# Optimization experiments

Measured on AMD Instinct MI355X. Metric: run time of the kernel, lower is better.

The kernel has to match this reference:

```python
import math
import jax, jax.numpy as jnp
from jax import lax

D_MODEL = 1024
BATCH = 4
SEQ = 4096
DEPTH = 4
DEC_BATCH = 4
DEC_SEQ = 8192

CHUNK = 128
EPS = 1e-6
N_BRANCH = 3
BRANCH_DIM = 1024
SSD_HEADS = 16
SSD_HEAD_DIM = 64
SSD_DIM = SSD_HEADS * SSD_HEAD_DIM
SSD_GROUPS = 2
SSD_STATE = 128
SSD_CONV = 4
SSD_CONV_CH = SSD_DIM + 2 * SSD_GROUPS * SSD_STATE
ML_HEADS = 4
ML_QK = 128
ML_V = 256
ML_QK_DIM = ML_HEADS * ML_QK
ML_V_DIM = ML_HEADS * ML_V
RET_HEADS = 4
RET_QK = 128
RET_V = 256
RET_QK_DIM = RET_HEADS * RET_QK
RET_V_DIM = RET_HEADS * RET_V
ROPE_BASE = 10000.0
FFN_DIM = -(-8 * D_MODEL // (3 * 256)) * 256
IN_SIZES = (SSD_DIM, SSD_CONV_CH, 2 * SSD_HEADS,
            ML_QK_DIM, ML_QK_DIM, ML_V_DIM, ML_V_DIM, 4 * ML_HEADS,
            RET_QK_DIM, RET_QK_DIM, RET_V_DIM, RET_V_DIM)
IN_COLS = sum(IN_SIZES)


F32 = jnp.float32


def split_cols(t, sizes):
    out, start = [], 0
    for n in sizes:
        out.append(t[..., start:start + n])
        start += n
    return out


def _flip(t):
    return jnp.flip(t, axis=1)


def rms_norm(x, g):
    xf = x.astype(F32)
    y = xf * lax.rsqrt(jnp.mean(xf * xf, axis=-1, keepdims=True) + EPS)
    return (y * g.astype(F32)).astype(x.dtype)


def head_rms_norm(y, g):
    y = y * lax.rsqrt(jnp.mean(y * y, axis=-1, keepdims=True) + EPS)
    return y.reshape(*y.shape[:-2], -1) * g.astype(F32)


def centred_conv(u, w, b):
    s = u.shape[1]
    left = SSD_CONV // 2
    right = SSD_CONV - 1 - left
    up = jnp.pad(u, ((0, 0), (left, right), (0, 0)))
    out = b
    for t in range(SSD_CONV):
        out = out + up[:, t:t + s] * w[t]
    return out


def rotary(t, pos):
    half = t.shape[-1] // 2
    inv = ROPE_BASE ** (-jnp.arange(half, dtype=F32) / half)
    ang = pos[:, None] * inv
    cos = jnp.cos(ang)[None, :, None, :]
    sin = jnp.sin(ang)[None, :, None, :]
    t1, t2 = t[..., :half], t[..., half:]
    return jnp.concatenate([t1 * cos - t2 * sin, t1 * sin + t2 * cos], axis=-1)


def ssd_scan(x, dt, a, bm, cm):
    bsz, s = x.shape[0], x.shape[1]
    nc = s // CHUNK
    e = SSD_HEADS // SSD_GROUPS
    x = x.reshape(bsz, nc, CHUNK, SSD_GROUPS, e, SSD_HEAD_DIM)
    dt = dt.reshape(bsz, nc, CHUNK, SSD_GROUPS, e)
    bm = bm.reshape(bsz, nc, CHUNK, SSD_GROUPS, SSD_STATE)
    cm = cm.reshape(bsz, nc, CHUNK, SSD_GROUPS, SSD_STATE)
    cs = jnp.cumsum(dt * a.reshape(SSD_GROUPS, e), axis=2)
    xdt = x * dt[..., None]
    tri = jnp.tril(jnp.ones((CHUNK, CHUNK), dtype=bool))[:, :, None, None]
    seg = cs[:, :, :, None] - cs[:, :, None, :]
    decay = jnp.exp(jnp.where(tri, seg, -jnp.inf))
    cb = jnp.einsum('bclgn,bcsgn->bclsg', cm, bm)
    y_diag = jnp.einsum('bclsge,bcsgep->bclgep', cb[..., None] * decay, xdt)
    to_end = jnp.exp(cs[:, :, -1:] - cs)
    states = jnp.einsum('bclgn,bclge,bclgep->bcgepn', bm, to_end, xdt)
    chunk_decay = jnp.exp(cs[:, :, -1])

    def step(h, inp):
        st, dec = inp
        return h * dec[..., None, None] + st, h

    h0 = jnp.zeros((bsz, SSD_GROUPS, e, SSD_HEAD_DIM, SSD_STATE), F32)
    _, prev = lax.scan(step, h0, (jnp.moveaxis(states, 1, 0), jnp.moveaxis(chunk_decay, 1, 0)))
    prev = jnp.moveaxis(prev, 0, 1)
    y_off = jnp.einsum('bclgn,bcgepn,bclge->bclgep', cm, prev, jnp.exp(cs))
    return (y_diag + y_off).reshape(bsz, s, SSD_HEADS, SSD_HEAD_DIM)


def ssd_mixer(z, xbc, dt_raw, conv_w, conv_b, a_log, dt_bias, d_skip, norm_g):
    dtype = z.dtype
    bsz, s = z.shape[0], z.shape[1]
    xbc = jax.nn.silu(centred_conv(xbc.astype(F32), conv_w.astype(F32), conv_b.astype(F32)))
    xs, bm, cm = split_cols(xbc, (SSD_DIM, SSD_GROUPS * SSD_STATE, SSD_GROUPS * SSD_STATE))
    xs = xs.reshape(bsz, s, SSD_HEADS, SSD_HEAD_DIM)
    bm = bm.reshape(bsz, s, SSD_GROUPS, SSD_STATE)
    cm = cm.reshape(bsz, s, SSD_GROUPS, SSD_STATE)
    dt = jax.nn.softplus(dt_raw.astype(F32).reshape(bsz, s, 2, SSD_HEADS) + dt_bias.astype(F32))
    a = -jnp.exp(a_log.astype(F32))
    y_f = ssd_scan(xs, dt[:, :, 0], a[0], bm, cm)
    y_b = _flip(ssd_scan(_flip(xs), _flip(dt[:, :, 1]), a[1], _flip(bm), _flip(cm)))
    y = y_f + y_b + xs * d_skip.astype(F32)[:, None]
    y = y.reshape(bsz, s, SSD_DIM) * jax.nn.silu(z.astype(F32))
    return rms_norm(y, norm_g).astype(dtype)


def mlstm_scan(q, k, v, i_pre, f_pre):
    bsz, s = q.shape[0], q.shape[1]
    nc = s // CHUNK

    def chunks(t):
        return jnp.moveaxis(t.reshape(bsz, nc, CHUNK, *t.shape[2:]), 1, 0)

    tri = jnp.tril(jnp.ones((CHUNK, CHUNK), dtype=bool))[None, :, :, None]

    def step(carry, inp):
        c_st, n_st, m_st = carry
        qq, kk, vv, ii, lf = inp
        bcum = jnp.cumsum(lf, axis=1)
        logd = jnp.where(tri, bcum[:, :, None] - bcum[:, None] + ii[:, None], -jnp.inf)
        inter = bcum + m_st[:, None]
        m_t = jnp.maximum(inter, jnp.max(logd, axis=2))
        w = jnp.exp(logd - m_t[:, :, None])
        w_inter = jnp.exp(inter - m_t)
        scores = jnp.einsum('bthd,bshd->btsh', qq, kk) * w
        num = (jnp.einsum('btsh,bshv->bthv', scores, vv)
               + w_inter[..., None] * jnp.einsum('bthd,bhdv->bthv', qq, c_st))
        den = jnp.sum(scores, axis=2) + w_inter * jnp.einsum('bthd,bhd->bth', qq, n_st)
        h = num / jnp.maximum(jnp.abs(den), jnp.exp(-m_t))[..., None]
        btot = bcum[:, -1]
        log_end = btot[:, None] - bcum + ii
        m_new = jnp.maximum(btot + m_st, jnp.max(log_end, axis=1))
        w_end = jnp.exp(log_end - m_new[:, None])
        dec = jnp.exp(btot + m_st - m_new)
        c_new = dec[..., None, None] * c_st + jnp.einsum('blh,blhd,blhv->bhdv', w_end, kk, vv)
        n_new = dec[..., None] * n_st + jnp.einsum('blh,blhd->bhd', w_end, kk)
        return (c_new, n_new, m_new), h

    carry0 = (jnp.zeros((bsz, ML_HEADS, ML_QK, ML_V), F32),
              jnp.zeros((bsz, ML_HEADS, ML_QK), F32),
              jnp.zeros((bsz, ML_HEADS), F32))
    xs = (chunks(q), chunks(k), chunks(v), chunks(i_pre), chunks(jax.nn.log_sigmoid(f_pre)))
    _, h = lax.scan(step, carry0, xs)
    return jnp.moveaxis(h, 0, 1).reshape(bsz, s, ML_HEADS, ML_V)


def mlstm_mixer(q, k, v, o, gates, gate_bias, norm_g):
    dtype = o.dtype
    bsz, s = q.shape[0], q.shape[1]
    q = q.astype(F32).reshape(bsz, s, ML_HEADS, ML_QK) * (ML_QK ** -0.5)
    k = k.astype(F32).reshape(bsz, s, ML_HEADS, ML_QK)
    v = v.astype(F32).reshape(bsz, s, ML_HEADS, ML_V)
    g = gates.astype(F32).reshape(bsz, s, 4, ML_HEADS) + gate_bias.astype(F32)
    h_f = mlstm_scan(q, k, v, g[:, :, 0], g[:, :, 1])
    h_b = _flip(mlstm_scan(_flip(q), _flip(k), _flip(v), _flip(g[:, :, 2]), _flip(g[:, :, 3])))
    h = head_rms_norm(h_f + h_b, norm_g)
    return (jax.nn.sigmoid(o.astype(F32)) * h).astype(dtype)


def retention_scan(q, k, v, log_gamma, include_diag):
    bsz, s = q.shape[0], q.shape[1]
    nc = s // CHUNK
    qc = q.reshape(bsz, nc, CHUNK, RET_HEADS, RET_QK)
    kc = k.reshape(bsz, nc, CHUNK, RET_HEADS, RET_QK)
    vc = v.reshape(bsz, nc, CHUNK, RET_HEADS, RET_V)
    pos = jnp.arange(CHUNK, dtype=F32)
    dist = pos[:, None] - pos[None, :]
    mask = (dist >= 0) if include_diag else (dist > 0)
    dmat = jnp.where(mask[:, :, None], jnp.exp(jnp.maximum(dist, 0.0)[:, :, None] * log_gamma), 0.0)
    scores = jnp.einsum('bclhd,bcshd->bclsh', qc, kc) * dmat
    y_intra = jnp.einsum('bclsh,bcshv->bclhv', scores, vc)
    zeta = jnp.exp((CHUNK - 1 - pos)[:, None] * log_gamma)
    xi = jnp.exp((pos + 1)[:, None] * log_gamma)
    states = jnp.einsum('bcshd,sh,bcshv->bchdv', kc, zeta, vc)
    chunk_decay = jnp.exp(CHUNK * log_gamma)

    def step(r, st):
        return r * chunk_decay[:, None, None] + st, r

    r0 = jnp.zeros((bsz, RET_HEADS, RET_QK, RET_V), F32)
    _, prev = lax.scan(step, r0, jnp.moveaxis(states, 1, 0))
    prev = jnp.moveaxis(prev, 0, 1)
    y_cross = jnp.einsum('bclhd,bchdv,lh->bclhv', qc, prev, xi)
    return (y_intra + y_cross).reshape(bsz, s, RET_HEADS, RET_V)


def retention_mixer(q, k, v, g, norm_g):
    dtype = g.dtype
    bsz, s = q.shape[0], q.shape[1]
    pos = jnp.arange(s, dtype=F32)
    q = rotary(q.astype(F32).reshape(bsz, s, RET_HEADS, RET_QK), pos)
    k = rotary(k.astype(F32).reshape(bsz, s, RET_HEADS, RET_QK), pos) * (RET_QK ** -0.5)
    v = v.astype(F32).reshape(bsz, s, RET_HEADS, RET_V)
    log_gamma = jnp.log(1.0 - jnp.exp(jnp.linspace(math.log(1.0 / 32.0), math.log(1.0 / 512.0), RET_HEADS, dtype=F32)))
    y = (retention_scan(q, k, v, log_gamma, True)
         + _flip(retention_scan(_flip(q), _flip(k), _flip(v), log_gamma, False)))
    y = head_rms_norm(y, norm_g)
    return (jax.nn.silu(g.astype(F32)) * y).astype(dtype)


def encoder_trunk(x, norm_mix_g, w_in, w_gate, b_gate, conv_w, conv_b, ssd_a_log, ssd_dt_bias,
                  ssd_d, ssd_norm_g, mlstm_gate_bias, mlstm_norm_g, ret_norm_g, w_branch, w_out,
                  norm_ffn_g, w_ffn_gate, w_ffn_up, w_ffn_down, final_norm_g):
    for layer in range(DEPTH):
        u = rms_norm(x, norm_mix_g[layer])
        (ssd_z, ssd_xbc, ssd_dt, ml_q, ml_k, ml_v, ml_o, ml_g,
# ... rest of the reference not shown
```

## Files before the change

kernel.hip:

```cpp
#include <hip/hip_runtime.h>
#include <hip/hip_cooperative_groups.h>
#include <cstdio>
namespace cg = cooperative_groups;
#define LAS __attribute__((address_space(3)))
typedef unsigned short bf16_t;
typedef short bf16x8 __attribute__((ext_vector_type(8)));
typedef float f32x4 __attribute__((ext_vector_type(4)));
typedef float f32x16 __attribute__((ext_vector_type(16)));
typedef unsigned u32x4 __attribute__((ext_vector_type(4)));
typedef unsigned u32x2 __attribute__((ext_vector_type(2)));

constexpr int D = 1024, T = 16384, FF = 2816, NPROJ = 8752, PLD = 8960;
constexpr int C_Z = 0, C_XBC = 1024, C_DT = 2560, C_MLQ = 2592, C_MLK = 3104, C_MLV = 3616, C_MLO = 4640, C_MLG = 5664,
              C_RTQ = 5680, C_RTK = 6192, C_RTV = 6704, C_RTG = 7728;
constexpr float EPS = 1e-6f;

constexpr size_t WS_W1 = 0;
constexpr size_t WS_WG = WS_W1 + (size_t)PLD * 1024 * 2;
constexpr size_t WS_W2 = WS_WG + (size_t)3072 * 1024 * 2;
constexpr size_t WS_W3 = WS_W2 + (size_t)3072 * 1024 * 2;
constexpr size_t WS_W4 = WS_W3 + (size_t)1024 * 3072 * 2;
constexpr size_t WS_W5 = WS_W4 + (size_t)5632 * 1024 * 2;
constexpr size_t WS_XB = WS_W5 + (size_t)1024 * FF * 2;
constexpr size_t WS_SSQ = WS_XB + (size_t)T * 1024 * 2;
constexpr size_t WS_GS = WS_SSQ + (size_t)T * 16 * 4;
constexpr size_t WS_PROJ = WS_GS + (size_t)T * 48 * 4;
constexpr size_t WS_XC = WS_PROJ + (size_t)T * PLD * 2;
constexpr size_t WS_YF = WS_XC + (size_t)T * 1536 * 2;
constexpr size_t WS_YB = WS_YF + (size_t)T * 3072 * 2;
constexpr size_t WS_ACT = WS_YB + (size_t)T * 3072 * 2;
constexpr size_t WS_END = WS_ACT + (size_t)T * 3072 * 2;
constexpr size_t WS_HID = WS_PROJ;
constexpr size_t WS_GATE = WS_ACT;
constexpr int ACT_COL = 1024;
constexpr size_t WS_GATED = WS_YF;
constexpr size_t WS_BAR = WS_END;
constexpr size_t WS_WB = WS_END + 16384;
constexpr size_t WS_DEN = WS_WB + WS_XB;
constexpr size_t WS_TOTAL = WS_DEN + (size_t)2 * 4 * T * 2 * 4;

struct Params {
  const float* in[22];
  float* out;
  unsigned char* ws;
};

__device__ __forceinline__ int opaque_tid() { int t = threadIdx.x; asm volatile("" : "+v"(t)); return t; }
// ... 109 lines not shown
        for (int a = 0; a < 2; ++a)
#pragma unroll
            for (int b = 0; b < 2; ++b)
#pragma unroll
                for (int m = 0; m < 4; ++m)
#pragma unroll
                    for (int n = 0; n < 2; ++n) acc[a][b][m][n] = (f32x4){0.f, 0.f, 0.f, 0.f};
        cur = nxt; cA = nA; cB = nB; ++ui;
    }
    PG8_WAIT_V(0);
    if (wr == 0) PG8_BAR;
    PG8_BAR;
#undef PG8_SA
#undef PG8_SB
#undef PG8_STAGE
#undef PG8_LDA
#undef PG8_LDB
#undef PG8_MMA
#undef PG8_WAIT_V
#undef PG8_WAIT_L
#undef PG8_BAR
#undef PG8_SCHED
}
}
using pg8::Unit;

__device__ __forceinline__ float row_rstd(const float* ssq, int row) {
  const f32x4 a = *(const f32x4*)(ssq + (size_t)row * 4) + *(const f32x4*)(ssq + (size_t)(T + row) * 4) + *(const f32x4*)(ssq + (size_t)(2 * T + row) * 4) + *(const f32x4*)(ssq + (size_t)(3 * T + row) * 4);
  return rsqrtf((a[0] + a[1] + a[2] + a[3]) * (1.0f / 1024.0f) + EPS);
}

struct EpiProj {
  static constexpr bool PERM = true;
  bf16_t* proj; float* gs; const float* ssq;
  __device__ __forceinline__ void operator()(const f32x4 (&acc)[2][2][4][2], const Unit& u, int wr, int wc, int fr, int fq) const {
    const int row0 = u.pm * 256 + wr * 64 + fr, col0 = u.pn * 256 + wc * 32 + 8 * fq;
#pragma unroll
    for (int ai = 0; ai < 2; ++ai) {
      float rs[4];
#pragma unroll
      for (int m = 0; m < 4; ++m) rs[m] = row_rstd(ssq, row0 + ai * 128 + m * 16);
#pragma unroll
      for (int m = 0; m < 4; ++m) {
        const int row = row0 + ai * 128 + m * 16;
#pragma unroll
        for (int bj = 0; bj < 2; ++bj) {
          const int c = col0 + bj * 128;
          f32x4 v0 = acc[ai][bj][m][0] * rs[m], v1 = acc[ai][bj][m][1] * rs[m];
          if (c < NPROJ) { u32x4 w; w.x = cvt_pk_bf16(v0[0], v0[1]); w.y = cvt_pk_bf16(v0[2], v0[3]); w.z = cvt_pk_bf16(v1[0], v1[1]); w.w = cvt_pk_bf16(v1[2], v1[3]);
            *(u32x4*)(proj + (size_t)row * PLD + c) = w; }
          if (c >= C_DT && c < C_DT + 32) { float* q = gs + (size_t)row * 32 + (c - C_DT); *(f32x4*)q = v0; *(f32x4*)(q + 4) = v1; }
          if (c >= C_MLG && c < C_MLG + 16) { float* q = gs + (size_t)T * 32 + (size_t)row * 16 + (c - C_MLG); *(f32x4*)q = v0; *(f32x4*)(q + 4) = v1; }
        }
      }
    }
  }
};
struct EpiGate {
  static constexpr bool PERM = true;
  bf16_t* gate; const float* bias; const float* ssq;
  __device__ __forceinline__ void operator()(const f32x4 (&acc)[2][2][4][2], const Unit& u, int wr, int wc, int fr, int fq) const {
    const int row0 = u.pm * 256 + wr * 64 + fr, col0 = u.pn * 256 + wc * 32 + 8 * fq;
    float rs[2][4]; f32x4 bv[2][2];
#pragma unroll
    for (int bj = 0; bj < 2; ++bj) { bv[bj][0] = *(const f32x4*)(bias + col0 + bj * 128); bv[bj][1] = *(const f32x4*)(bias + col0 + bj * 128 + 4); }
#pragma unroll
    for (int ai = 0; ai < 2; ++ai)
#pragma unroll
      for (int m = 0; m < 4; ++m) rs[ai][m] = row_rstd(ssq, row0 + ai * 128 + m * 16);
#pragma unroll
    for (int ai = 0; ai < 2; ++ai)
#pragma unroll
      for (int m = 0; m < 4; ++m) {
        const int row = row0 + ai * 128 + m * 16;
#pragma unroll
        for (int bj = 0; bj < 2; ++bj) {
          const int c = col0 + bj * 128;
          f32x4 v0 = acc[ai][bj][m][0] * rs[ai][m] + bv[bj][0], v1 = acc[ai][bj][m][1] * rs[ai][m] + bv[bj][1];
#pragma unroll
          for (int j = 0; j < 4; ++j) { v0[j] = sigmoidf_(v0[j]); v1[j] = sigmoidf_(v1[j]); }
          u32x4 w; w.x = cvt_pk_bf16(v0[0], v0[1]); w.y = cvt_pk_bf16(v0[2], v0[3]); w.z = cvt_pk_bf16(v1[0], v1[1]); w.w = cvt_pk_bf16(v1[2], v1[3]);
          *(u32x4*)(gate + (size_t)row * 3072 + c) = w;
        }
      }
  }
// ... 63 lines not shown
          }
        sq += __shfl_xor(sq, 16); sq += __shfl_xor(sq, 32);
        if (fq == 0) ssq[((size_t)u.pn * T + row) * 4 + wc] = sq;
      }
  }
};
struct EpiFfn {
  static constexpr bool PERM = true;
  bf16_t* hid; const float* ssq;
  __device__ __forceinline__ void operator()(const f32x4 (&acc)[2][2][4][2], const Unit& u, int wr, int wc, int fr, int fq) const {
    const int row0 = u.pm * 256 + wr * 64 + fr, hc = u.pn * 128 + wc * 32 + 8 * fq;
    float rs[2][4];
#pragma unroll
    for (int ai = 0; ai < 2; ++ai)
#pragma unroll
      for (int m = 0; m < 4; ++m) rs[ai][m] = row_rstd(ssq, row0 + ai * 128 + m * 16);
#pragma unroll
    for (int ai = 0; ai < 2; ++ai)
#pragma unroll
      for (int m = 0; m < 4; ++m) {
        const int row = row0 + ai * 128 + m * 16; const float r = rs[ai][m];
        f32x4 o0, o1;
#pragma unroll
        for (int j = 0; j < 4; ++j) {
          o0[j] = siluf_(acc[ai][0][m][0][j] * r) * (acc[ai][1][m][0][j] * r);
          o1[j] = siluf_(acc[ai][0][m][1][j] * r) * (acc[ai][1][m][1][j] * r);
        }
        u32x4 w; w.x = cvt_pk_bf16(o0[0], o0[1]); w.y = cvt_pk_bf16(o0[2], o0[3]); w.z = cvt_pk_bf16(o1[0], o1[1]); w.w = cvt_pk_bf16(o1[2], o1[3]);
        *(u32x4*)(hid + (size_t)row * FF + hc) = w;
      }
  }
};

__device__ __forceinline__ void cvt_tile(LAS float* tl, const float* src, int sld, int k0, int n0, int nvalid, const float* scale,
                                         bf16_t* dst, int dld, int r0, int c0, int ncopy) {
  const int tid = opaque_tid();
#pragma unroll
  for (int it = 0; it < 2; ++it) {
    const int k = (tid >> 4) + it * 32, n4 = (tid & 15) * 4;
    f32x4 v = (f32x4){0.f, 0.f, 0.f, 0.f};
    if (n0 + n4 < nvalid) v = __builtin_nontemporal_load((const f32x4*)(src + (size_t)(k0 + k) * sld + n0 + n4));
    const float s = scale ? scale[k0 + k] : 1.f;
    tl[k * 65 + n4 + 0] = v[0] * s; tl[k * 65 + n4 + 1] = v[1] * s; tl[k * 65 + n4 + 2] = v[2] * s; tl[k * 65 + n4 + 3] = v[3] * s;
  }
  __syncthreads();
  const int n = tid >> 3, k8 = (tid & 7) * 8;
  u32x4 w;
  w.x = cvt_pk_bf16(tl[(k8 + 0) * 65 + n], tl[(k8 + 1) * 65 + n]); w.y = cvt_pk_bf16(tl[(k8 + 2) * 65 + n], tl[(k8 + 3) * 65 + n]);
  w.z = cvt_pk_bf16(tl[(k8 + 4) * 65 + n], tl[(k8 + 5) * 65 + n]); w.w = cvt_pk_bf16(tl[(k8 + 6) * 65 + n], tl[(k8 + 7) * 65 + n]);
  for (int cp = 0; cp < ncopy; ++cp) *(u32x4*)(dst + (size_t)(r0 + n) * dld + c0 + cp * 1024 + k8) = w;
  __syncthreads();
}

__device__ void phase_convert(const Params& p, int layer, LAS unsigned char* lds, int parity, int first, int stride) {
  LAS float* tl = (LAS float*)lds;
  const float* gmix = p.in[2] + layer * 1024;
  const float* w_in = p.in[3] + (size_t)layer * 1024 * NPROJ;
  const float* w_gate = p.in[4] + (size_t)layer * 1024 * 3072;
  const float* w_branch = p.in[15] + (size_t)layer * 3 * 1024 * 1024;
  const float* w_out = p.in[16] + (size_t)layer * 1024 * 1024;
  const float* gffn = p.in[17] + layer * 1024;
  const float* w_fg = p.in[18] + (size_t)layer * 1024 * FF;
  const float* w_fu = p.in[19] + (size_t)layer * 1024 * FF;
  const float* w_fd = p.in[20] + (size_t)layer * FF * 1024;
  unsigned char* wb = p.ws + (parity ? WS_WB : 0);
  bf16_t* W1 = (bf16_t*)(wb + WS_W1); bf16_t* WG = (bf16_t*)(wb + WS_WG); bf16_t* W2 = (bf16_t*)(wb + WS_W2);
  bf16_t* W3 = (bf16_t*)(wb + WS_W3); bf16_t* W4 = (bf16_t*)(wb + WS_W4); bf16_t* W5 = (bf16_t*)(wb + WS_W5);
  for (int t = first; t < 6144; t += stride) {
    int i = t;
    const float* src; const float* scale = nullptr; bf16_t* dst; int sld, k0, n0, nvalid, dld, r0, ncopy = 1;
    if (i < 2240) { const int nt = i >> 4; k0 = (i & 15) * 64; n0 = nt * 64; src = w_in; sld = NPROJ; nvalid = NPROJ; scale = gmix; dst = W1; dld = 1024; r0 = n0; }
    else if ((i -= 2240) < 768) { const int nt = i >> 4; k0 = (i & 15) * 64; n0 = nt * 64; src = w_gate; sld = 3072; nvalid = 3072; scale = gmix; dst = WG; dld = 1024; r0 = n0; }
    else if ((i -= 768) < 768) { const int br = i >> 8, j = i & 255, nt = j >> 4; k0 = (j & 15) * 64; n0 = nt * 64; src = w_branch + (size_t)br * 1024 * 1024; sld = 1024; nvalid = 1024; dst = W2; dld = 1024; r0 = br * 1024 + n0; }
    else if ((i -= 768) < 256) { const int nt = i >> 4; k0 = (i & 15) * 64; n0 = nt * 64; src = w_out; sld = 1024; nvalid = 1024; dst = W3; dld = 1024; r0 = n0; }
    else if ((i -= 256) < 1408) { const int nt = i >> 4, pp = nt >> 2, half = (nt >> 1) & 1, sub = nt & 1; k0 = (i & 15) * 64; n0 = pp * 128 + sub * 64; src = half ? w_fu : w_fg; sld = FF; nvalid = FF; scale = gffn; dst = W4; dld = 1024; r0 = pp * 256 + half * 128 + sub * 64; }
    else { i -= 1408; const int nt = i / 44; k0 = (i % 44) * 64; n0 = nt * 64; src = w_fd; sld = 1024; nvalid = 1024; dst = W5; dld = FF; r0 = n0; }
    cvt_tile(tl, src, sld, k0, n0, nvalid, scale, dst, dld, r0, k0, ncopy);
  }
}

__device__ void phase_load_rows(const float* xin, bf16_t* xb, float* ssq) {
  const int tid_ = opaque_tid(); const int lane = tid_ & 63, wid = tid_ >> 6;
  for (int row = blockIdx.x * 8 + wid; row < T; row += gridDim.x * 8) {
    float sq = 0.f;
#pragma unroll
    for (int i = 0; i < 4; ++i) {
      const size_t off = (size_t)row * 1024 + i * 256 + lane * 4;
      const f32x4 v = *(const f32x4*)(xin + off);
      u32x2 w; w.x = cvt_pk_bf16(v[0], v[1]); w.y = cvt_pk_bf16(v[2], v[3]); *(u32x2*)(xb + off) = w;
      sq += (v[0] * v[0] + v[1] * v[1]) + (v[2] * v[2] + v[3] * v[3]);
    }
#pragma unroll
    for (int o = 1; o < 64; o <<= 1) sq += __shfl_xor(sq, o);
    if (lane < 16) ssq[((size_t)(lane >> 2) * T + row) * 4 + (lane & 3)] = lane == 0 ? sq : 0.f;
  }
}
__device__ void phase_final_norm(const bf16_t* xb, float* out, const float* ssq, const float* g) {
  const int tid_ = opaque_tid(); const int lane = tid_ & 63, wid = tid_ >> 6;
  for (int row = blockIdx.x * 8 + wid; row < T; row += gridDim.x * 8) {
    const float rs = row_rstd(ssq, row);
#pragma unroll
    for (int i = 0; i < 4; ++i) {
      const size_t off = (size_t)row * 1024 + i * 256 + lane * 4;
      const u32x2 w = *(const u32x2*)(xb + off); const f32x4 gg = *(const f32x4*)(g + i * 256 + lane * 4);
      const f32x4 v = (f32x4){bflo(w.x), bfhi(w.x), bflo(w.y), bfhi(w.y)};
      *(f32x4*)(out + off) = v * rs * gg;
    }
  }
}

// ... 72 lines not shown
}

template <int BR, bool DEN>
__device__ void mixer_item(const Params& p, LAS unsigned char* lds, int layer, int S, int seq, int dir, int ht) {
  const int tid = opaque_tid(), wid = __builtin_amdgcn_readfirstlane(tid >> 6), lane = tid & 63, rb = wid >> 1, cb = wid & 1;
  const bf16_t* proj = (const bf16_t*)(p.ws + WS_PROJ);
  const bf16_t* xc = (const bf16_t*)(p.ws + WS_XC);
  const float* gs = (const float*)(p.ws + WS_GS);
  bf16_t* yout = (bf16_t*)(p.ws + (dir ? WS_YB : WS_YF));
  LAS float* vC = (LAS float*)(lds + MX_VEC); LAS float* vMu = vC + 128; LAS float* vW = vC + 256; LAS float* vR = vC + 384; LAS float* vCl = vC + 512; LAS float* vVs = vC + 640; LAS float* sc = vC + 896;
  constexpr bool STAB = (BR == 1);
  int hd, vt, ocol;
  if (BR == 0) { hd = ht; vt = 0; ocol = ht * 64; } else if (DEN) { hd = ht; vt = 0; ocol = 0; } else { hd = ht >> 2; vt = ht & 3; ocol = (BR == 1 ? 1024 : 2048) + hd * 256 + vt * 64; }
  float cst_a = 0.f, cst_b = 0.f, cst_c = 0.f;
  if (BR == 0) { cst_a = -expf(p.in[8][layer * 32 + dir * 16 + hd]); cst_b = p.in[9][layer * 32 + dir * 16 + hd]; }
  if (BR == 1) { cst_b = p.in[12][layer * 16 + (2 * dir) * 4 + hd]; cst_c = p.in[12][layer * 16 + (2 * dir + 1) * 4 + hd]; }
  if (BR == 2) { cst_a = logf(1.0f - exp2f(-5.0f - (4.0f / 3.0f) * (float)hd)); }
  const int nc = S / 128;
  const int seqbase = seq * S;
  f32x16 Hacc;
#pragma unroll
  for (int j = 0; j < 16; ++j) Hacc[j] = 0.f;
  float m_st = 0.f;
  { unsigned z0 = 0u; asm volatile("" : "+v"(z0)); const u32x4 zv = (u32x4){z0, z0, z0, z0};
    for (int i = tid; i < 64 * MXP / 16; i += 512) *(LAS u32x4*)(lds + MX_HT + i * 16) = zv;
    if (tid < 16) *(LAS u32x4*)(lds + MX_N + tid * 16) = zv; }

  u32x4 ra[8], rv[2]; float rg[4] = {0.f, 0.f, 0.f, 0.f};
#define MX_ISSUE_LOADS(ci_) do { \
    const int tk_ = seqbase + (ci_) * 128; \
    { \
      _Pragma("unroll") for (int it = 0; it < 4; ++it) { const int id = it * 512 + tid, row = id >> 4, ch = id & 15; \
        if (BR == 1) { const bf16_t* src = proj + (size_t)(tk_ + row) * PLD + hd * 128 + ch * 8; ra[it] = *(const u32x4*)(src + C_MLQ); ra[4 + it] = *(const u32x4*)(src + C_MLK); } \
        else if (BR == 2) { const bf16_t* src = proj + (size_t)(tk_ + row) * PLD + hd * 128 + ch * 8; ra[it] = *(const u32x4*)(src + C_RTQ); ra[4 + it] = *(const u32x4*)(src + C_RTK); } \
        else { const bf16_t* src = xc + (size_t)(tk_ + row) * 1536 + (hd >> 3) * 128 + ch * 8; ra[it] = *(const u32x4*)(src + 1280); ra[4 + it] = *(const u32x4*)(src + 1024); } } \
    } \
    _Pragma("unroll") for (int it = 0; it < 2; ++it) { const int id = it * 512 + tid, row = id >> 3, ch = id & 7; \
      if (DEN) rv[it] = (u32x4){0x3F803F80u, 0x3F803F80u, 0x3F803F80u, 0x3F803F80u}; \
      else if (BR == 0) rv[it] = *(const u32x4*)(xc + (size_t)(tk_ + row) * 1536 + hd * 64 + ch * 8); \
      else rv[it] = *(const u32x4*)(proj + (size_t)(tk_ + row) * PLD + (BR == 1 ? C_MLV : C_RTV) + hd * 256 + vt * 64 + ch * 8); } \
    if (wid == 0 && BR != 2) { const int q0_ = dir ? 127 - 2 * lane : 2 * lane, q1_ = dir ? 126 - 2 * lane : 2 * lane + 1; \
      if (BR == 0) { rg[0] = gs[(size_t)(tk_ + q0_) * 32 + dir * 16 + hd]; rg[1] = gs[(size_t)(tk_ + q1_) * 32 + dir * 16 + hd]; } \
      else { const float* gg = gs + (size_t)T * 32; rg[0] = gg[(size_t)(tk_ + q0_) * 16 + (2 * dir + 1) * 4 + hd]; rg[1] = gg[(size_t)(tk_ + q1_) * 16 + (2 * dir + 1) * 4 + hd]; \
        rg[2] = gg[(size_t)(tk_ + q0_) * 16 + (2 * dir) * 4 + hd]; rg[3] = gg[(size_t)(tk_ + q1_) * 16 + (2 * dir) * 4 + hd]; } } \
  } while (0)
  MX_ISSUE_LOADS(dir ? nc - 1 : 0);

  for (int c = 0; c < nc; ++c) {
    const int ci = dir ? nc - 1 - c : c;
    const int tok0 = seqbase + ci * 128;
    if (wid == 0) {
      const int j0 = 2 * lane, j1 = j0 + 1;
      const int p0 = dir ? 127 - j0 : j0, p1 = dir ? 127 - j1 : j1;
      float l0, l1, b0 = 0.f, b1 = 0.f, d0 = 1.f, d1 = 1.f;
      if (BR == 0) {
        d0 = softplusf_(rg[0] + cst_b); d1 = softplusf_(rg[1] + cst_b);
        l0 = d0 * cst_a; l1 = d1 * cst_a;
      } else if (BR == 1) {
        l0 = -softplusf_(-(rg[0] + cst_c)); l1 = -softplusf_(-(rg[1] + cst_c));
        b0 = rg[2] + cst_b; b1 = rg[3] + cst_b;
      } else { l0 = cst_a; l1 = cst_a; }
      float run = l0 + l1;
#pragma unroll
      for (int o = 1; o < 64; o <<= 1) { const float t = __shfl_up(run, o); if (lane >= o) run += t; }
      const float A1 = run, A0 = run - l1;
      const float A_end = __shfl(A1, 63);
      const float c0 = b0 - A0, c1 = b1 - A1;
// ... 143 lines not shown
__device__ void phase_mixer(const Params& p, LAS unsigned char* lds, int layer, int S, int conv_layer, int conv_parity) {
  const int nseq = T / S, nitems = nseq * 2 * 52;
  for (int it = blockIdx.x; it < nitems; it += gridDim.x) {
    const int ht_ord = it / (nseq * 2), rem = it % (nseq * 2), seq = rem >> 1, dir = rem & 1;
#ifdef ONLY_BR
    mixer_item<ONLY_BR, false>(p, lds, layer, S, seq, dir, ht_ord & 15);
#else
    if (ht_ord < 16) mixer_item<1, false>(p, lds, layer, S, seq, dir, ht_ord);
    else if (ht_ord < 20) mixer_item<1, true>(p, lds, layer, S, seq, dir, ht_ord - 16);
    else if (ht_ord < 36) mixer_item<2, false>(p, lds, layer, S, seq, dir, ht_ord - 20);
    else mixer_item<0, false>(p, lds, layer, S, seq, dir, ht_ord - 36);
#endif
  }
  if (conv_layer >= 0) {
    const int G = gridDim.x, rem = nitems % G, nconv = G - rem;
    if ((int)blockIdx.x >= rem) phase_convert(p, conv_layer, lds, conv_parity, (int)blockIdx.x - rem, nconv);
  }
}

__device__ void phase_post(const Params& p, int layer) {
  const int tid_ = opaque_tid(); const int lane = tid_ & 63, wid = tid_ >> 6;
  const bf16_t* proj = (const bf16_t*)(p.ws + WS_PROJ); const bf16_t* xc = (const bf16_t*)(p.ws + WS_XC);
  const bf16_t* yf = (const bf16_t*)(p.ws + WS_YF); const bf16_t* yb = (const bf16_t*)(p.ws + WS_YB);
  const float* den = (const float*)(p.ws + WS_DEN);
  bf16_t* act = (bf16_t*)(p.ws + WS_PROJ) + ACT_COL;
  const float* dsk = p.in[10] + layer * 16; const float* g_ssd = p.in[11] + layer * 1024; const float* g_ml = p.in[13] + layer * 1024; const float* g_rt = p.in[14] + layer * 1024;
  for (int row = blockIdx.x * 8 + wid; row < T; row += gridDim.x * 8) {
    u32x4 wf[3][2], wb[3][2], wg[3][2], wx[2]; float dn[2][4];
#pragma unroll
    for (int br = 0; br < 3; ++br)
#pragma unroll
      for (int k = 0; k < 2; ++k) {
        const int c = br * 1024 + k * 512 + lane * 8;
        wf[br][k] = __builtin_nontemporal_load((const u32x4*)(yf + (size_t)row * 3072 + c)); wb[br][k] = __builtin_nontemporal_load((const u32x4*)(yb + (size_t)row * 3072 + c));
        const int gcol = (br == 0 ? C_Z : (br == 1 ? C_MLO : C_RTG)) + k * 512 + lane * 8;
        wg[br][k] = __builtin_nontemporal_load((const u32x4*)(proj + (size_t)row * PLD + gcol));
      }
#pragma unroll
    for (int k = 0; k < 2; ++k) {
      wx[k] = *(const u32x4*)(xc + (size_t)row * 1536 + k * 512 + lane * 8);
      const int h = k * 2 + (lane >> 5);
      const float* df = den + (((size_t)(0 * 4 + h) * T) + row) * 2; const float* db = den + (((size_t)(1 * 4 + h) * T) + row) * 2;
      dn[k][0] = df[0]; dn[k][1] = df[1]; dn[k][2] = db[0]; dn[k][3] = db[1];
    }
#pragma unroll
    for (int br = 0; br < 3; ++br) {
      float y[2][8], gt[2][8], sq[2];
#pragma unroll
      for (int k = 0; k < 2; ++k) {
        const unsigned aa[4] = {wf[br][k].x, wf[br][k].y, wf[br][k].z, wf[br][k].w}, bb[4] = {wb[br][k].x, wb[br][k].y, wb[br][k].z, wb[br][k].w}, gg[4] = {wg[br][k].x, wg[br][k].y, wg[br][k].z, wg[br][k].w};
        float nf = 1.f, nb = 1.f;
        if (br == 1) { nf = 1.0f / fmaxf(fabsf(dn[k][0]), dn[k][1]); nb = 1.0f / fmaxf(fabsf(dn[k][2]), dn[k][3]); }
#pragma unroll
        for (int w = 0; w < 4; ++w) {
          y[k][2 * w] = bflo(aa[w]) * nf + bflo(bb[w]) * nb; y[k][2 * w + 1] = bfhi(aa[w]) * nf + bfhi(bb[w]) * nb;
          gt[k][2 * w] = bflo(gg[w]); gt[k][2 * w + 1] = bfhi(gg[w]);
        }
        if (br == 0) {
          const float dd = dsk[k * 8 + (lane >> 3)];
          const unsigned xx[4] = {wx[k].x, wx[k].y, wx[k].z, wx[k].w};
#pragma unroll
          for (int w = 0; w < 4; ++w) { y[k][2 * w] += bflo(xx[w]) * dd; y[k][2 * w + 1] += bfhi(xx[w]) * dd; }
#pragma unroll
          for (int e = 0; e < 8; ++e) y[k][e] *= siluf_(gt[k][e]);
        }
        float q = 0.f;
#pragma unroll
        for (int e = 0; e < 8; ++e) q += y[k][e] * y[k][e];
        q += __shfl_xor(q, 1); q += __shfl_xor(q, 2); q += __shfl_xor(q, 4); q += __shfl_xor(q, 8); q += __shfl_xor(q, 16);
// ... 96 lines not shown
            asm volatile("s_waitcnt vmcnt(0)" ::: "memory");
        } else {
            XB_SPIN(xb_ld(&bar[XB_XGEN(b.x)]) == gen, bar);
            __builtin_amdgcn_fence(__ATOMIC_ACQUIRE, "agent");
            asm volatile("s_waitcnt vmcnt(0)" ::: "memory");
        }
    }
    __syncthreads();
}
#define GSYNC() do { for (int r_ = 0; r_ < REP_SYNC; ++r_) { XcdBarrier xb_; xb_.bar = (unsigned*)(p.ws + WS_BAR); xb_.x = xb_xcc_id(); xb_.st = (volatile LAS unsigned*)(lds + LDS_XB); xcd_barrier(xb_); } } while (0)
__global__ void __launch_bounds__(512, 2) fwd_megakernel(Params p) {
  extern __shared__ __attribute__((aligned(16))) unsigned char smem[];
  LAS unsigned char* lds = (LAS unsigned char*)smem;
  cg::grid_group grid = cg::this_grid();
  if (threadIdx.x < 4) ((LAS unsigned*)(lds + LDS_XB))[threadIdx.x] = 0u;
  __syncthreads();
  (void)xcd_barrier_post((unsigned*)(p.ws + WS_BAR), (volatile LAS unsigned*)(lds + LDS_XB));
  grid.sync();
  const int G = gridDim.x, bid = blockIdx.x;
#define WSP(T_, off) ((T_*)(p.ws + (off)))
  for (int pl = 0; pl < 12; ++pl) {
    int pass = pl >> 2, layer = pl & 3;
    asm volatile("" : "+s"(pass), "+s"(layer));
    const int S = pass == 0 ? 4096 : 8192;
    {
      if (pl == 0) phase_convert(p, 0, lds, 0, (int)blockIdx.x, (int)gridDim.x);
      unsigned char* wcur = p.ws + ((pl & 1) ? WS_WB : 0);
      if (layer == 0) {
        if ((PH_MASK & 2) && pass > 0) phase_final_norm(WSP(bf16_t, WS_XB), p.out + (size_t)(pass - 1) * T * 1024, WSP(float, WS_SSQ), p.in[21]);
        GSYNC();
        if (PH_MASK & 2) phase_load_rows(pass == 0 ? p.in[0] : p.in[1] + (size_t)(pass - 1) * T * 1024, WSP(bf16_t, WS_XB), WSP(float, WS_SSQ));
      }
      GSYNC();
      for (int r_ = 0; r_ < REP_G1; ++r_) if (PH_MASK & 4) { pg8::Gemm g{WSP(bf16_t, WS_XB), (bf16_t*)(wcur + WS_W1), T, PLD, 1024, 1024, 1 << 20, 0}; pg8::StaticOrder so; so.init(T, PLD, G, bid); EpiProj E{WSP(bf16_t, WS_PROJ), WSP(float, WS_GS), WSP(float, WS_SSQ)}; pg8::gemm_phase(lds, g, so, E); }
      GSYNC();
      phase_rope(WSP(bf16_t, WS_PROJ), S);
      for (int r_ = 0; r_ < REP_MISC; ++r_) if (PH_MASK & 8) phase_conv(WSP(bf16_t, WS_PROJ), WSP(bf16_t, WS_XC), p.in[6] + layer * 4 * 1536, p.in[7] + layer * 1536, S);
      GSYNC();
      for (int r_ = 0; r_ < REP_MIX; ++r_) if (PH_MASK & 16) phase_mixer(p, lds, layer, S, pl < 11 ? ((pl + 1) & 3) : -1, (pl + 1) & 1);
      GSYNC();
      for (int ph_ = 0; ph_ < 2; ++ph_) {
        if (((ph_ ^ (bid >> 3)) & 1) != 0) { for (int r_ = 0; r_ < REP_MISC; ++r_) if (PH_MASK & 32) phase_post(p, layer); }
        else { for (int r2_ = 0; r2_ < REP_G2; ++r2_) if (PH_MASK & 64) { pg8::Gemm g{WSP(bf16_t, WS_XB), (bf16_t*)(wcur + WS_WG), T, 3072, 1024, 1024, 1 << 20, 0}; pg8::StaticOrder so; so.init(T, 3072, G, bid); EpiGate E{WSP(bf16_t, WS_GATE), p.in[5] + layer * 3072, WSP(float, WS_SSQ)}; pg8::gemm_phase(lds, g, so, E); } }
      }
      GSYNC();
      if (PH_MASK & 128) { pg8::Gemm g{WSP(bf16_t, WS_PROJ) + ACT_COL, (bf16_t*)(wcur + WS_W2), T, 3072, 1024, PLD, 4, 1024}; pg8::BranchOrder so; so.init(T, G, bid); EpiBranch E{WSP(bf16_t, WS_GATE), WSP(bf16_t, WS_GATED)}; pg8::gemm_phase(lds, g, so, E); }
      GSYNC();
      if (PH_MASK & 256) { pg8::Gemm g{WSP(bf16_t, WS_GATED), (bf16_t*)(wcur + WS_W3), T, 1024, 1024, 1024, 1 << 20, 0}; pg8::StaticOrder so; so.init(T, 1024, G, bid); EpiRes E{WSP(bf16_t, WS_XB), WSP(float, WS_SSQ)}; pg8::gemm_phase(lds, g, so, E); }
      GSYNC();
      for (int r4_ = 0; r4_ < REP_G4; ++r4_) if (PH_MASK & 512) { pg8::Gemm g{WSP(bf16_t, WS_XB), (bf16_t*)(wcur + WS_W4), T, 5632, 1024, 1024, 1 << 20, 0}; pg8::StaticOrder so; so.init(T, 5632, G, bid); EpiFfn E{WSP(bf16_t, WS_HID), WSP(float, WS_SSQ)}; pg8::gemm_phase(lds, g, so, E); }
      GSYNC();
      if (PH_MASK & 1024) { pg8::Gemm g{WSP(bf16_t, WS_HID), (bf16_t*)(wcur + WS_W5), T, 1024, FF, FF, 1 << 20, 0}; pg8::StaticOrder so; so.init(T, 1024, G, bid); EpiRes E{WSP(bf16_t, WS_XB), WSP(float, WS_SSQ)}; pg8::gemm_phase(lds, g, so, E); }
      GSYNC();
    }
  }
  phase_final_norm(WSP(bf16_t, WS_XB), p.out + (size_t)2 * T * 1024, WSP(float, WS_SSQ), p.in[21]);
}

extern "C" void kernel_launch(void* const* d_in, const int* in_sizes, int n_in, void* d_out, int out_size, void* d_ws, size_t ws_size, hipStream_t stream) {
  static int grid_blocks = 0;
  if (!grid_blocks) {
    int dev = 0, cus = 0, per_cu = 0;
    (void)hipGetDevice(&dev);
    (void)hipDeviceGetAttribute(&cus, hipDeviceAttributeMultiprocessorCount, dev);
    if (hipFuncSetAttribute((const void*)fwd_megakernel, hipFuncAttributeMaxDynamicSharedMemorySize, LDS_BYTES) != hipSuccess) fprintf(stderr, "hipFuncSetAttribute failed\n");
    if (hipOccupancyMaxActiveBlocksPerMultiprocessor(&per_cu, (const void*)fwd_megakernel, 512, LDS_BYTES) != hipSuccess || per_cu < 1) { fprintf(stderr, "occupancy query: %d\n", per_cu); per_cu = 1; }
    (void)hipGetLastError();
    grid_blocks = cus * per_cu;
    if (ws_size < WS_TOTAL || n_in != 22) { fprintf(stderr, "kernel_launch: workspace %zu < %zu or n_in %d\n", ws_size, (size_t)WS_TOTAL, n_in); }
// ... 10 lines not shown
```

Baseline: 18.55 ms.

## Fuse rotary embedding into input-projection GEMM epilogue via permuted weight columns

Reorders the columns of the combined input-projection weight during conversion so the retention q/k rotary pairs land in the same 256-column GEMM tile, 128 apart. The projection epilogue then applies the rotary rotation, and the key scaling, directly in registers, which removes the separate phase_rope pass over the projection buffer. The mixer load indexing and the column offsets are updated to match the new layout. It also swaps several nontemporal loads for plain loads. The cost is extra sin/cos work in the epilogue and a more complex column mapping during weight conversion.

```diff
diff --git a/kernel.hip b/kernel.hip
--- a/kernel.hip
+++ b/kernel.hip
@@ -11,8 +11,7 @@
 typedef unsigned u32x2 __attribute__((ext_vector_type(2)));
 
 constexpr int D = 1024, T = 16384, FF = 2816, NPROJ = 8752, PLD = 8960;
-constexpr int C_Z = 0, C_XBC = 1024, C_DT = 2560, C_MLQ = 2592, C_MLK = 3104, C_MLV = 3616, C_MLO = 4640, C_MLG = 5664,
-              C_RTQ = 5680, C_RTK = 6192, C_RTV = 6704, C_RTG = 7728;
+constexpr int C_Z = 0, C_XBC = 1024, C_MLQ = 2560, C_RTQ = 3072, C_RTK = 3584, C_MLK = 4096, C_MLV = 4608, C_MLO = 5632, C_RTV = 6656, C_RTG = 7680, C_DT = 8704, C_MLG = 8736;
 constexpr float EPS = 1e-6f;
 
 constexpr size_t WS_W1 = 0;
@@ -188,9 +187,16 @@
 
 struct EpiProj {
   static constexpr bool PERM = true;
-  bf16_t* proj; float* gs; const float* ssq;
+  bf16_t* proj; float* gs; const float* ssq; int smask;
   __device__ __forceinline__ void operator()(const f32x4 (&acc)[2][2][4][2], const Unit& u, int wr, int wc, int fr, int fq) const {
     const int row0 = u.pm * 256 + wr * 64 + fr, col0 = u.pn * 256 + wc * 32 + 8 * fq;
+    const bool rot = (u.pn >= 12) && (u.pn < 16);
+    float inv[8];
+    if (rot) {
+#pragma unroll
+      for (int e = 0; e < 8; ++e) inv[e] = __builtin_amdgcn_exp2f(-(float)((wc * 32 + 8 * fq + e) & 63) * (13.287712379549449f / 64.0f)) * 0.15915494309189535f;
+    }
+    const float ksc = (u.pn >= 14) ? 0.08838834764831845f : 1.0f;
 #pragma unroll
     for (int ai = 0; ai < 2; ++ai) {
       float rs[4];
@@ -199,14 +205,30 @@
 #pragma unroll
       for (int m = 0; m < 4; ++m) {
         const int row = row0 + ai * 128 + m * 16;
-#pragma unroll
-        for (int bj = 0; bj < 2; ++bj) {
-          const int c = col0 + bj * 128;
-          f32x4 v0 = acc[ai][bj][m][0] * rs[m], v1 = acc[ai][bj][m][1] * rs[m];
-          if (c < NPROJ) { u32x4 w; w.x = cvt_pk_bf16(v0[0], v0[1]); w.y = cvt_pk_bf16(v0[2], v0[3]); w.z = cvt_pk_bf16(v1[0], v1[1]); w.w = cvt_pk_bf16(v1[2], v1[3]);
-            *(u32x4*)(proj + (size_t)row * PLD + c) = w; }
-          if (c >= C_DT && c < C_DT + 32) { float* q = gs + (size_t)row * 32 + (c - C_DT); *(f32x4*)q = v0; *(f32x4*)(q + 4) = v1; }
-          if (c >= C_MLG && c < C_MLG + 16) { float* q = gs + (size_t)T * 32 + (size_t)row * 16 + (c - C_MLG); *(f32x4*)q = v0; *(f32x4*)(q + 4) = v1; }
+        if (rot) {
+          const float pos = (float)(row & smask), sc = rs[m] * ksc;
+          float o1[8], o2[8];
+#pragma unroll
+          for (int e = 0; e < 8; ++e) {
+            float r = pos * inv[e]; r = r - floorf(r);
+            const float sn = __builtin_amdgcn_sinf(r), cs = __builtin_amdgcn_cosf(r);
+            const float t1 = acc[ai][0][m][e >> 2][e & 3] * sc, t2 = acc[ai][1][m][e >> 2][e & 3] * sc;
+            o1[e] = t1 * cs - t2 * sn; o2[e] = t1 * sn + t2 * cs;
+          }
+          u32x4 w1, w2;
+          w1.x = cvt_pk_bf16(o1[0], o1[1]); w1.y = cvt_pk_bf16(o1[2], o1[3]); w1.z = cvt_pk_bf16(o1[4], o1[5]); w1.w = cvt_pk_bf16(o1[6], o1[7]);
+          w2.x = cvt_pk_bf16(o2[0], o2[1]); w2.y = cvt_pk_bf16(o2[2], o2[3]); w2.z = cvt_pk_bf16(o2[4], o2[5]); w2.w = cvt_pk_bf16(o2[6], o2[7]);
+          *(u32x4*)(proj + (size_t)row * PLD + col0) = w1; *(u32x4*)(proj + (size_t)row * PLD + col0 + 128) = w2;
+        } else {
+#pragma unroll
+          for (int bj = 0; bj < 2; ++bj) {
+            const int c = col0 + bj * 128;
+            f32x4 v0 = acc[ai][bj][m][0] * rs[m], v1 = acc[ai][bj][m][1] * rs[m];
+            if (c < NPROJ) { u32x4 w; w.x = cvt_pk_bf16(v0[0], v0[1]); w.y = cvt_pk_bf16(v0[2], v0[3]); w.z = cvt_pk_bf16(v1[0], v1[1]); w.w = cvt_pk_bf16(v1[2], v1[3]);
+              *(u32x4*)(proj + (size_t)row * PLD + c) = w; }
+            if (c >= C_DT && c < C_DT + 32) { float* q = gs + (size_t)row * 32 + (c - C_DT); *(f32x4*)q = v0; *(f32x4*)(q + 4) = v1; }
+            if (c >= C_MLG && c < C_MLG + 16) { float* q = gs + (size_t)T * 32 + (size_t)row * 16 + (c - C_MLG); *(f32x4*)q = v0; *(f32x4*)(q + 4) = v1; }
+          }
         }
       }
     }
@@ -336,14 +358,29 @@
   }
 };
 
+__device__ __forceinline__ int map_w1(int r) {
+  if (r < 2560) return r;
+  if (r < 3072) return r + 32;
+  if (r < 4096) { const int isk = r >= 3584, q = r - (isk ? 3584 : 3072), t = q >> 8, w = q & 255, head = 2 * t + ((w >> 6) & 1), half = w >> 7, i = w & 63;
+                  return (isk ? 6192 : 5680) + head * 128 + half * 64 + i; }
+  if (r < 4608) return r - 4096 + 3104;
+  if (r < 5632) return r - 4608 + 3616;
+  if (r < 6656) return r - 5632 + 4640;
+  if (r < 7680) return r - 6656 + 6704;
+  if (r < 8704) return r - 7680 + 7728;
+  if (r < 8736) return r - 8704 + 2560;
+  if (r < 8752) return r - 8736 + 5664;
+  return -1;
+}
 __device__ __forceinline__ void cvt_tile(LAS float* tl, const float* src, int sld, int k0, int n0, int nvalid, const float* scale,
-                                         bf16_t* dst, int dld, int r0, int c0, int ncopy) {
+                                         bf16_t* dst, int dld, int r0, int c0, int ncopy, bool w1map) {
   const int tid = opaque_tid();
 #pragma unroll
   for (int it = 0; it < 2; ++it) {
     const int k = (tid >> 4) + it * 32, n4 = (tid & 15) * 4;
     f32x4 v = (f32x4){0.f, 0.f, 0.f, 0.f};
-    if (n0 + n4 < nvalid) v = __builtin_nontemporal_load((const f32x4*)(src + (size_t)(k0 + k) * sld + n0 + n4));
+    const int sc_ = w1map ? map_w1(n0 + n4) : (n0 + n4 < nvalid ? n0 + n4 : -1);
+    if (sc_ >= 0) v = *(const f32x4*)(src + (size_t)(k0 + k) * sld + sc_);
     const float s = scale ? scale[k0 + k] : 1.f;
     tl[k * 65 + n4 + 0] = v[0] * s; tl[k * 65 + n4 + 1] = v[1] * s; tl[k * 65 + n4 + 2] = v[2] * s; tl[k * 65 + n4 + 3] = v[3] * s;
   }
@@ -379,7 +416,7 @@
     else if ((i -= 768) < 256) { const int nt = i >> 4; k0 = (i & 15) * 64; n0 = nt * 64; src = w_out; sld = 1024; nvalid = 1024; dst = W3; dld = 1024; r0 = n0; }
     else if ((i -= 256) < 1408) { const int nt = i >> 4, pp = nt >> 2, half = (nt >> 1) & 1, sub = nt & 1; k0 = (i & 15) * 64; n0 = pp * 128 + sub * 64; src = half ? w_fu : w_fg; sld = FF; nvalid = FF; scale = gffn; dst = W4; dld = 1024; r0 = pp * 256 + half * 128 + sub * 64; }
     else { i -= 1408; const int nt = i / 44; k0 = (i % 44) * 64; n0 = nt * 64; src = w_fd; sld = 1024; nvalid = 1024; dst = W5; dld = FF; r0 = n0; }
-    cvt_tile(tl, src, sld, k0, n0, nvalid, scale, dst, dld, r0, k0, ncopy);
+    cvt_tile(tl, src, sld, k0, n0, nvalid, scale, dst, dld, r0, k0, ncopy, t < 2240);
   }
 }
 
@@ -518,7 +555,7 @@
     { \
       _Pragma("unroll") for (int it = 0; it < 4; ++it) { const int id = it * 512 + tid, row = id >> 4, ch = id & 15; \
         if (BR == 1) { const bf16_t* src = proj + (size_t)(tk_ + row) * PLD + hd * 128 + ch * 8; ra[it] = *(const u32x4*)(src + C_MLQ); ra[4 + it] = *(const u32x4*)(src + C_MLK); } \
-        else if (BR == 2) { const bf16_t* src = proj + (size_t)(tk_ + row) * PLD + hd * 128 + ch * 8; ra[it] = *(const u32x4*)(src + C_RTQ); ra[4 + it] = *(const u32x4*)(src + C_RTK); } \
+        else if (BR == 2) { const bf16_t* src = proj + (size_t)(tk_ + row) * PLD + (hd >> 1) * 256 + (ch >> 3) * 128 + (hd & 1) * 64 + (ch & 7) * 8; ra[it] = *(const u32x4*)(src + C_RTQ); ra[4 + it] = *(const u32x4*)(src + C_RTK); } \
         else { const bf16_t* src = xc + (size_t)(tk_ + row) * 1536 + (hd >> 3) * 128 + ch * 8; ra[it] = *(const u32x4*)(src + 1280); ra[4 + it] = *(const u32x4*)(src + 1024); } } \
     } \
     _Pragma("unroll") for (int it = 0; it < 2; ++it) { const int id = it * 512 + tid, row = id >> 3, ch = id & 7; \
@@ -728,9 +765,9 @@
 #pragma unroll
       for (int k = 0; k < 2; ++k) {
         const int c = br * 1024 + k * 512 + lane * 8;
-        wf[br][k] = __builtin_nontemporal_load((const u32x4*)(yf + (size_t)row * 3072 + c)); wb[br][k] = __builtin_nontemporal_load((const u32x4*)(yb + (size_t)row * 3072 + c));
+        wf[br][k] = *(const u32x4*)(yf + (size_t)row * 3072 + c); wb[br][k] = *(const u32x4*)(yb + (size_t)row * 3072 + c);
         const int gcol = (br == 0 ? C_Z : (br == 1 ? C_MLO : C_RTG)) + k * 512 + lane * 8;
-        wg[br][k] = __builtin_nontemporal_load((const u32x4*)(proj + (size_t)row * PLD + gcol));
+        wg[br][k] = *(const u32x4*)(proj + (size_t)row * PLD + gcol);
       }
 #pragma unroll
     for (int k = 0; k < 2; ++k) {
@@ -893,9 +930,8 @@
         if (PH_MASK & 2) phase_load_rows(pass == 0 ? p.in[0] : p.in[1] + (size_t)(pass - 1) * T * 1024, WSP(bf16_t, WS_XB), WSP(float, WS_SSQ));
       }
       GSYNC();
-      for (int r_ = 0; r_ < REP_G1; ++r_) if (PH_MASK & 4) { pg8::Gemm g{WSP(bf16_t, WS_XB), (bf16_t*)(wcur + WS_W1), T, PLD, 1024, 1024, 1 << 20, 0}; pg8::StaticOrder so; so.init(T, PLD, G, bid); EpiProj E{WSP(bf16_t, WS_PROJ), WSP(float, WS_GS), WSP(float, WS_SSQ)}; pg8::gemm_phase(lds, g, so, E); }
+      for (int r_ = 0; r_ < REP_G1; ++r_) if (PH_MASK & 4) { pg8::Gemm g{WSP(bf16_t, WS_XB), (bf16_t*)(wcur + WS_W1), T, PLD, 1024, 1024, 1 << 20, 0}; pg8::StaticOrder so; so.init(T, PLD, G, bid); EpiProj E{WSP(bf16_t, WS_PROJ), WSP(float, WS_GS), WSP(float, WS_SSQ), S - 1}; pg8::gemm_phase(lds, g, so, E); }
       GSYNC();
-      phase_rope(WSP(bf16_t, WS_PROJ), S);
       for (int r_ = 0; r_ < REP_MISC; ++r_) if (PH_MASK & 8) phase_conv(WSP(bf16_t, WS_PROJ), WSP(bf16_t, WS_XC), p.in[6] + layer * 4 * 1536, p.in[7] + layer * 1536, S);
       GSYNC();
       for (int r_ = 0; r_ < REP_MIX; ++r_) if (PH_MASK & 16) phase_mixer(p, lds, layer, S, pl < 11 ? ((pl + 1) & 3) : -1, (pl + 1) & 1);
```

New measurement: 18.43 ms. No clear change (-0.6%).
